# Kernel tuning notes

Hardware: AMD Instinct MI355X
Metric: run time of the kernel (lower is better)

## Reference

```python
"""One inference step of a one-layer hybrid streaming encoder trunk (chunk-causal).

Layer (pre-RMSNorm, plain residual adds):
  xn = RMSNorm(x)
  [q|k|v|u|vb|gA|gB] = xn @ w_in                    (single combined input projection)
  A = chunk-band attention (own chunk + 8 previous 64-frame chunks, learned clipped rel-pos bias per head)
  S = spatial gating unit: gelu(u) * (W_s_causal @ RMSNorm(gelu(vb)) + b_s), 128-frame chunks, 8 channel groups
  x = x + (sigmoid(gA) * (A @ w_branch_a) + sigmoid(gB) * (S @ w_branch_b)) @ w_out
  h = RMSNorm(x) @ w_up ; h = causal depthwise conv (width 3) over positions ; x = x + (gelu(h_gate) * h_val) @ w_down
Final RMSNorm.

Inputs:
  x_prompt        (BATCH, SEQ, D_MODEL)        first frames of new streams, positions 0..SEQ-1
  x_sample        (DEC_BATCH, DEC_SEQ, D_MODEL) next frames of running streams, positions PAST_LEN..PAST_LEN+DEC_SEQ-1
  cache_k/cache_v (DEPTH, DEC_BATCH, min(8*CHUNK, PAST_LEN), N_HEADS_A, HEAD_DIM)  newest attention rows
  cache_ffn_conv  (DEPTH, DEC_BATCH, CONV_W-1, 2*D_FF)  last up-projected rows of the ConvFFN
  weights (leading DEPTH axis except the final norm gain)

Returns the tuple:
  y_prompt        (BATCH, SEQ, D_MODEL)
  y_sample        (DEC_BATCH, DEC_SEQ, D_MODEL)
  new_k_prompt    (DEPTH, BATCH, min(8*CHUNK, SEQ), N_HEADS_A, HEAD_DIM)   newest K rows left by the prompt
  new_v_prompt    (DEPTH, BATCH, min(8*CHUNK, SEQ), N_HEADS_A, HEAD_DIM)
  new_k_sample    (DEPTH, DEC_BATCH, DEC_SEQ, N_HEADS_A, HEAD_DIM)        K rows of the new frames
  new_v_sample    (DEPTH, DEC_BATCH, DEC_SEQ, N_HEADS_A, HEAD_DIM)
  new_sgu_v_sample(DEPTH, DEC_BATCH, DEC_SEQ, D_SGU)                     normalised v rows of the new SGU chunk
  new_conv_prompt (DEPTH, BATCH, CONV_W-1, 2*D_FF)                       last up-projected rows (prompt)
  new_conv_sample (DEPTH, DEC_BATCH, CONV_W-1, 2*D_FF)                   updated conv buffer (sample)
"""
import jax, jax.numpy as jnp
from jax import lax

D_MODEL = 2048
BATCH = 4
SEQ = 8192
DEPTH = 1
DEC_BATCH = 32
DEC_SEQ = 16
PAST_LEN = 2048

CHUNK = 64
N_LEFT_CHUNKS = 8
KV_WINDOW = N_LEFT_CHUNKS * CHUNK
BAND = KV_WINDOW + CHUNK
D_ATTN = D_MODEL // 2
N_HEADS_A = 8
HEAD_DIM = D_ATTN // N_HEADS_A
MAX_REL = 256
D_SGU = D_MODEL // 2
N_GROUPS_B = 8
GROUP_DIM_B = D_SGU // N_GROUPS_B
SGU_CHUNK = 128
D_FF = 5632
CONV_W = 3
EPS = 1e-6
SPLITS = (D_ATTN, 2 * D_ATTN, 3 * D_ATTN, 3 * D_ATTN + D_SGU, 3 * D_ATTN + 2 * D_SGU,
          3 * D_ATTN + 2 * D_SGU + D_MODEL)
D_IN = 3 * D_ATTN + 2 * D_SGU + 2 * D_MODEL


def rms_norm(x, g):
    x32 = x.astype(jnp.float32)
    inv = lax.rsqrt(jnp.mean(x32 * x32, axis=-1, keepdims=True) + EPS)
    return (x32 * inv).astype(x.dtype) * g


def mixer_inputs(x, norm_g, w_in, sgu_norm_g):
    B, T, _ = x.shape
    xn = rms_norm(x, norm_g)
    h = xn @ w_in
    q, k, v, u, vb, ga, gb = jnp.split(h, SPLITS, axis=-1)
    heads = lambda t: t.reshape(B, T, N_HEADS_A, HEAD_DIM)
    u = jax.nn.gelu(u, approximate=False)
    vb = rms_norm(jax.nn.gelu(vb, approximate=False), sgu_norm_g)
    return heads(q), heads(k), heads(v), u, vb, ga, gb


def band_attention(q, k, v, bias, mask):
    s = jnp.einsum('bqhd,bkhd->bhqk', q, k).astype(jnp.float32) * (HEAD_DIM ** -0.5)
    s = jnp.where(mask, s + bias.astype(jnp.float32), -1e30)
    p = jax.nn.softmax(s, axis=-1).astype(v.dtype)
    return jnp.einsum('bhqk,bkhd->bqhd', p, v)


def rel_bias_lookup(rel_bias, dist):
    return rel_bias[:, jnp.clip(dist, -MAX_REL, MAX_REL) + MAX_REL]


def chunk_attention_prompt(q, k, v, rel_bias):
    B, T, H, Dh = q.shape
    nc = T // CHUNK
    pad = ((0, 0), (KV_WINDOW, 0), (0, 0), (0, 0))
    kp, vp = jnp.pad(k, pad), jnp.pad(v, pad)
    i = jnp.arange(CHUNK)[:, None]
    j = jnp.arange(BAND)[None, :]
    bias = rel_bias_lookup(rel_bias, i - j + KV_WINDOW)
    qc = q.reshape(B, nc, CHUNK, H, Dh).transpose(1, 0, 2, 3, 4)

    def one_chunk(args):
        c, q_blk = args
        start = c * CHUNK
        k_band = lax.dynamic_slice_in_dim(kp, start, BAND, axis=1)
        v_band = lax.dynamic_slice_in_dim(vp, start, BAND, axis=1)
        k_pos = start - KV_WINDOW + jnp.arange(BAND)
        mask = jnp.broadcast_to((k_pos >= 0)[None, :], (CHUNK, BAND))
        return band_attention(q_blk, k_band, v_band, bias, mask)

    out = lax.map(one_chunk, (jnp.arange(nc), qc))
    return out.transpose(1, 0, 2, 3, 4).reshape(B, T, H * Dh)


def chunk_attention_sample(q, k_new, v_new, k_cache, v_cache, rel_bias):
    B, S, H, Dh = q.shape
    L = k_cache.shape[1]
    k = jnp.concatenate([k_cache, k_new], axis=1)
    v = jnp.concatenate([v_cache, v_new], axis=1)
    q_pos = PAST_LEN + jnp.arange(S)
    k_pos = jnp.concatenate([PAST_LEN - L + jnp.arange(L), PAST_LEN + jnp.arange(S)])
    cq = q_pos[:, None] // CHUNK
    ck = k_pos[None, :] // CHUNK
    mask = (ck <= cq) & (cq - ck <= N_LEFT_CHUNKS)
    bias = rel_bias_lookup(rel_bias, q_pos[:, None] - k_pos[None, :])
    return band_attention(q, k, v, bias, mask).reshape(B, S, H * Dh)


def causal_sgu_weights(w_s):
    return w_s * jnp.tril(jnp.ones((SGU_CHUNK, SGU_CHUNK), w_s.dtype))


def sgu_prompt(u, vb, w_s, b_s):
    B, T, _ = vb.shape
    nc = T // SGU_CHUNK
    vg = vb.reshape(B, nc, SGU_CHUNK, N_GROUPS_B, GROUP_DIM_B)
    mixed = jnp.einsum('gij,bcjgd->bcigd', causal_sgu_weights(w_s), vg)
    mixed = mixed + b_s.T[None, None, :, :, None]
    return u * mixed.reshape(B, T, D_SGU)


def sgu_sample(u, vb, w_s, b_s):
    B, S, _ = vb.shape
    vg = vb.reshape(B, S, N_GROUPS_B, GROUP_DIM_B)
    w = causal_sgu_weights(w_s)[:, :S, :S]
    mixed = jnp.einsum('gij,bjgd->bigd', w, vg) + b_s[:, :S].T[None, :, :, None]
    return u * mixed.reshape(B, S, D_SGU)


def merge_branches(x, a, s, ga, gb, w_branch_a, w_branch_b, w_out):
    m = jax.nn.sigmoid(ga) * (a @ w_branch_a) + jax.nn.sigmoid(gb) * (s @ w_branch_b)
    return x + m @ w_out


def conv_ffn(x, h_hist, norm_g, w_up, conv_w, conv_b, w_down):
    T = x.shape[1]
    h = rms_norm(x, norm_g) @ w_up
    h_ext = jnp.concatenate([h_hist, h], axis=1)
    hc = conv_b + sum(conv_w[t] * h_ext[:, t:t + T] for t in range(CONV_W))
    gate, val = jnp.split(hc, 2, axis=-1)
    y = x + (jax.nn.gelu(gate, approximate=False) * val) @ w_down
    return y, h_ext[:, -(CONV_W - 1):]


def layer_prompt(x, norm_mix_g, w_in, rel_bias, sgu_norm_g, w_s, b_s, w_branch_a, w_branch_b,
                 w_out, norm_ffn_g, w_up, conv_w, conv_b, w_down):
    B, T, _ = x.shape
    q, k, v, u, vb, ga, gb = mixer_inputs(x, norm_mix_g, w_in, sgu_norm_g)
    a = chunk_attention_prompt(q, k, v, rel_bias)
    s = sgu_prompt(u, vb, w_s, b_s)
    x = merge_branches(x, a, s, ga, gb, w_branch_a, w_branch_b, w_out)
    h_hist = jnp.zeros((B, CONV_W - 1, 2 * D_FF), x.dtype)
    x, conv_state = conv_ffn(x, h_hist, norm_ffn_g, w_up, conv_w, conv_b, w_down)
    keep = min(KV_WINDOW, T)
    return x, k[:, T - keep:], v[:, T - keep:], conv_state


def layer_sample(x, k_cache, v_cache, conv_cache, norm_mix_g, w_in, rel_bias, sgu_norm_g, w_s, b_s,
                 w_branch_a, w_branch_b, w_out, norm_ffn_g, w_up, conv_w, conv_b, w_down):
    q, k, v, u, vb, ga, gb = mixer_inputs(x, norm_mix_g, w_in, sgu_norm_g)
    a = chunk_attention_sample(q, k, v, k_cache, v_cache, rel_bias)
    s = sgu_sample(u, vb, w_s, b_s)
    x = merge_branches(x, a, s, ga, gb, w_branch_a, w_branch_b, w_out)
    x, conv_state = conv_ffn(x, conv_cache, norm_ffn_g, w_up, conv_w, conv_b, w_down)
    return x, k, v, vb, conv_state


def setup_inputs(seed: int = 0) -> dict:
    key = jax.random.key(seed)
    ks = jax.random.split(key, 24)
    f32 = jnp.float32
    nrm = lambda k, shape, scale: jax.random.normal(k, shape, f32) * scale
    L = min(KV_WINDOW, PAST_LEN)
    return {
        "x_prompt": nrm(ks[0], (BATCH, SEQ, D_MODEL), 1.0),
        "x_sample": nrm(ks[1], (DEC_BATCH, DEC_SEQ, D_MODEL), 1.0),
        "cache_k": nrm(ks[2], (DEPTH, DEC_BATCH, L, N_HEADS_A, HEAD_DIM), 1.0),
        "cache_v": nrm(ks[3], (DEPTH, DEC_BATCH, L, N_HEADS_A, HEAD_DIM), 1.0),
        "cache_ffn_conv": nrm(ks[4], (DEPTH, DEC_BATCH, CONV_W - 1, 2 * D_FF), 1.0),
        "norm_mix_g": 1.0 + nrm(ks[5], (DEPTH, D_MODEL), 0.02),
        "w_in": nrm(ks[6], (DEPTH, D_MODEL, D_IN), D_MODEL ** -0.5),
        "rel_bias": nrm(ks[7], (DEPTH, N_HEADS_A, 2 * MAX_REL + 1), 0.5),
        "sgu_norm_g": 1.0 + nrm(ks[8], (DEPTH, D_SGU), 0.02),
        "w_s": nrm(ks[9], (DEPTH, N_GROUPS_B, SGU_CHUNK, SGU_CHUNK), SGU_CHUNK ** -0.5),
        "b_s": 1.0 + nrm(ks[10], (DEPTH, N_GROUPS_B, SGU_CHUNK), 0.1),
        "w_branch_a": nrm(ks[11], (DEPTH, D_ATTN, D_MODEL), D_ATTN ** -0.5),
        "w_branch_b": nrm(ks[12], (DEPTH, D_SGU, D_MODEL), D_SGU ** -0.5),
        "w_out": nrm(ks[13], (DEPTH, D_MODEL, D_MODEL), D_MODEL ** -0.5),
        "norm_ffn_g": 1.0 + nrm(ks[14], (DEPTH, D_MODEL), 0.02),
        "w_up": nrm(ks[15], (DEPTH, D_MODEL, 2 * D_FF), D_MODEL ** -0.5),
        "conv_w": nrm(ks[16], (DEPTH, CONV_W, 2 * D_FF), CONV_W ** -0.5),
        "conv_b": nrm(ks[17], (DEPTH, 2 * D_FF), 0.01),
        "w_down": nrm(ks[18], (DEPTH, D_FF, D_MODEL), D_FF ** -0.5),
        "norm_final_g": 1.0 + nrm(ks[19], (D_MODEL,), 0.02),
    }


def reference(x_prompt, x_sample, cache_k, cache_v, cache_ffn_conv, norm_mix_g, w_in, rel_bias,
              sgu_norm_g, w_s, b_s, w_branch_a, w_branch_b, w_out, norm_ffn_g, w_up, conv_w, conv_b,
              w_down, norm_final_g):
    yp, ys = x_prompt, x_sample
    nk_p, nv_p, nc_p, nk_s, nv_s, nvb_s, nc_s = [], [], [], [], [], [], []
    for l in range(DEPTH):
        lp = (norm_mix_g[l], w_in[l], rel_bias[l], sgu_norm_g[l], w_s[l], b_s[l], w_branch_a[l],
              w_branch_b[l], w_out[l], norm_ffn_g[l], w_up[l], conv_w[l], conv_b[l], w_down[l])
        yp, kp_, vp_, cp_ = layer_prompt(yp, *lp)
        ys, ks_, vs_, vbs_, cs_ = layer_sample(ys, cache_k[l], cache_v[l], cache_ffn_conv[l], *lp)
        nk_p.append(kp_); nv_p.append(vp_); nc_p.append(cp_)
        nk_s.append(ks_); nv_s.append(vs_); nvb_s.append(vbs_); nc_s.append(cs_)
    y_prompt = rms_norm(yp, norm_final_g)
    y_sample = rms_norm(ys, norm_final_g)
    new_k_prompt = jnp.stack(nk_p)
    new_v_prompt = jnp.stack(nv_p)
    new_k_sample = jnp.stack(nk_s)
    new_v_sample = jnp.stack(nv_s)
    new_sgu_v_sample = jnp.stack(nvb_s)
    new_conv_prompt = jnp.stack(nc_p)
    new_conv_sample = jnp.stack(nc_s)
    return (y_prompt, y_sample, new_k_prompt, new_v_prompt, new_k_sample, new_v_sample,
            new_sgu_v_sample, new_conv_prompt, new_conv_sample)
```

## Files before the change

### kernel.hip

```cpp
#include <hip/hip_runtime.h>
#include <hip/hip_cooperative_groups.h>
#include <cstdio>
namespace cg = cooperative_groups;

#ifndef ONE_LAUNCH
#define ONE_LAUNCH 1
#endif

#define LAS __attribute__((address_space(3)))
typedef unsigned short bf16_t;
typedef short bf16x8 __attribute__((ext_vector_type(8)));
typedef float f32x4 __attribute__((ext_vector_type(4)));
typedef float f32x2 __attribute__((ext_vector_type(2)));
typedef unsigned u32x4 __attribute__((ext_vector_type(4)));
typedef unsigned u32x2 __attribute__((ext_vector_type(2)));

namespace C {
constexpr int MP = 32768, MS = 512, M = 33280, D = 2048, DIN = 9216, DH = 1024, DFF = 5632, DFF2 = 11264, MPAD = 33344, TP = 8192;
constexpr int VTS_LD = 544;
constexpr float EPS = 1e-6f;
constexpr size_t O_Y = 0, O_KP = 68157440, O_VP = 70254592, O_KS = 72351744, O_VS = 72876032, O_SGU = 73400320, O_CP = 73924608, O_CS = 74014720;
constexpr size_t W_SS1 = 0, W_SS2 = 147456, W_SS3 = 294912, W_WSB = 442368;
constexpr size_t W_WIN = 1048576, W_WA = 38797312, W_WB = 42991616, W_WO = 47185920, W_WUP = 55574528, W_WD = 101711872;
constexpr size_t W_QB = 125829120, W_KB = 193986560, W_X1G = W_QB;
// ... 13 lines not shown
    const f32x2 av = __builtin_elementwise_abs(v), d = av * 0.2316418882f + 1.0f;
    f32x2 t; t.x = __builtin_amdgcn_rcpf(d.x); t.y = __builtin_amdgcn_rcpf(d.y);
    f32x2 q = t * 0.5307027145f + (-0.7265760135f); q = q * t + 0.7107068705f; q = q * t + (-0.142248368f); q = q * t + 0.127414796f; q = q * t;
    const f32x2 s = (v * v) * (-0.72134752044f);
    f32x2 e; e.x = __builtin_amdgcn_exp2f(s.x); e.y = __builtin_amdgcn_exp2f(s.y);
    const f32x2 m = v * (q * e), r = v - m;
    f32x2 o; o.x = v.x < 0.f ? m.x : r.x; o.y = v.y < 0.f ? m.y : r.y; return o;
}
__device__ __forceinline__ f32x4 gelu4(f32x4 v) { f32x2 a = gelu_pk((f32x2){v[0], v[1]}), b = gelu_pk((f32x2){v[2], v[3]}); return (f32x4){a.x, a.y, b.x, b.y}; }
__device__ __forceinline__ float sigmoidf_(float x) { return __builtin_amdgcn_rcpf(1.0f + __builtin_amdgcn_exp2f(-1.4426950408889634f * x)); }
__device__ __forceinline__ f32x4 sigmoid4(f32x4 v) { return (f32x4){sigmoidf_(v[0]), sigmoidf_(v[1]), sigmoidf_(v[2]), sigmoidf_(v[3])}; }
__device__ __forceinline__ float dot4(f32x4 a) { return (a[0] * a[0] + a[1] * a[1]) + (a[2] * a[2] + a[3] * a[3]); }

struct Ptrs {
    const float *x_prompt, *x_sample, *cache_k, *cache_v, *cache_conv, *norm_mix_g, *w_in, *rel_bias, *sgu_norm_g, *w_s, *b_s, *w_a, *w_b, *w_out, *norm_ffn_g, *w_up, *conv_w, *conv_b, *w_down, *norm_final_g;
    float* out; unsigned char* ws;
};
struct Params { const float* in[20]; float* out; unsigned char* ws; int ph_lo, ph_hi; };

namespace pg8 {
constexpr int BM = 256, BK = 64, HALF = 128, HTB = HALF * BK * 2, STAGE_BYTES = 8 * HTB, NXCD = 8, WGM = 4;
__device__ __forceinline__ int lds_byte(int r, int c) { const int st = (r >> 4) * 2 + (c >> 5), rr = r & 15, cc = c & 31, ob = rr * 64 + cc * 2; return st * 1024 + (ob ^ (((ob >> 9) & 1) << 5)); }
__device__ __forceinline__ void stage_rc(int b, int& R, int& Cc) { const int st = b / 1024, sb = b % 1024, swz = sb ^ (((sb >> 9) & 1) << 5); R = (st >> 1) * 16 + swz / 64; Cc = (st & 1) * 32 + (swz % 64) / 2; }
__device__ __forceinline__ int perm32(int rho) { const int n = rho >> 4, i = rho & 15; return 8 * (i >> 2) + 4 * n + (i & 3); }

struct Unit { int pm, pn, sub; };
struct Gemm { const bf16_t *A0, *A1, *A2, *A3, *B0, *B1, *B2, *B3; int K; int ldk;
    __device__ __forceinline__ const bf16_t* pa(int s) const { return s == 0 ? A0 : (s == 1 ? A1 : (s == 2 ? A2 : A3)); }
    __device__ __forceinline__ const bf16_t* pb(int s) const { return s == 0 ? B0 : (s == 1 ? B1 : (s == 2 ? B2 : B3)); } };

struct Sched {
    int pm0, nM, nN, nsub, G, c;
    __device__ __forceinline__ bool next(int i, Unit& u) const {
        const int ii = i / nsub, sub = i - ii * nsub; const int nwg = nM * nN;
        const long L = (long)ii * G + c; if (L >= nwg) return false;
        int wgid = (int)L; { const int q = nwg / NXCD, r = nwg % NXCD, xcd = wgid % NXCD, off = wgid / NXCD; wgid = (xcd < r ? xcd * (q + 1) : r * (q + 1) + (xcd - r) * q) + off; }
        const int nig = WGM * nN, gid = wgid / nig, fm = gid * WGM, gsz = (nM - fm) < WGM ? (nM - fm) : WGM;
        u.pm = pm0 + fm + ((wgid % nig) % gsz); u.pn = (wgid % nig) / gsz; u.sub = sub; return true;
    }
};

struct SchedK4 {
    int G, c;
    __device__ __forceinline__ bool next(int i, Unit& u) const { const int L = i * G + c; if (L >= 64) return false; const int tile = L >> 2; u.pm = 128 + (tile & 1); u.pn = tile >> 1; u.sub = L & 3; return true; }
};
template <class Epi, class SchedT>
__device__ __forceinline__ void gemm_phase(LAS unsigned char* lds, const Gemm g, const SchedT& S, const Epi& E) {
    const int tid = threadIdx.x, wid = __builtin_amdgcn_readfirstlane(tid >> 6), lane = tid & 63, wr = wid >> 2, wc = wid & 3, fr = lane & 15, fq = lane >> 4;
    const int K = g.ldk, nt = g.K / BK;
    unsigned voffA[2], voffB[2];
#pragma unroll
    for (int i = 0; i < 2; ++i) { int R, Cc; stage_rc(tid * 16 + i * 8192, R, Cc); const int Rb = (R & ~31) + perm32(R & 31);
        voffA[i] = (unsigned)(R * K + Cc) * 2u; voffB[i] = (unsigned)(Rb * K + Cc) * 2u; }
    const size_t kstep = (size_t)(BK * 2);
    const size_t hstep = (size_t)HALF * K * 2;
    const size_t tstep = 2 * hstep;
    const unsigned ldsw = (unsigned)wid * 1024u;
    const int aoff = lds_byte(wr * 64 + fr, fq * 8), boff = lds_byte(wc * 32 + fr, fq * 8);
#define PG8_SA(b, h) (((b) * 2 + (h)) * HTB)
#define PG8_SB(b, h) ((4 + (b) * 2 + (h)) * HTB)
#define PG8_STAGE(bufoff, gbase, voff) do { _Pragma("unroll") for (int _i = 0; _i < 2; ++_i) \
        __builtin_amdgcn_global_load_lds((const unsigned*)((const char*)(gbase) + (voff)[_i]), (LAS unsigned*)(lds + (bufoff) + ldsw + _i * 8192), 16, 0, 0); } while (0)
#define PG8_LDA(dst, b, h) do { _Pragma("unroll") for (int m = 0; m < 4; ++m) _Pragma("unroll") for (int k = 0; k < 2; ++k) dst[m][k] = *(const LAS bf16x8*)(lds + PG8_SA(b, h) + aoff + m * 2048 + k * 1024); } while (0)
#define PG8_LDB(dst, b, h) do { _Pragma("unroll") for (int n = 0; n < 2; ++n) _Pragma("unroll") for (int k = 0; k < 2; ++k) dst[n][k] = *(const LAS bf16x8*)(lds + PG8_SB(b, h) + boff + n * 2048 + k * 1024); } while (0)
#define PG8_MMA(ai, bj, At, Bt) do { __builtin_amdgcn_s_setprio(1); _Pragma("unroll") for (int m = 0; m < 4; ++m) _Pragma("unroll") for (int n = 0; n < 2; ++n) _Pragma("unroll") for (int k = 0; k < 2; ++k) \
        acc[ai][bj][m][n] = __builtin_amdgcn_mfma_f32_16x16x32_bf16(Bt[n][k], At[m][k], acc[ai][bj][m][n], 0, 0, 0); __builtin_amdgcn_s_setprio(0); } while (0)
#define PG8_WAIT_V(n) asm volatile("s_waitcnt vmcnt(" #n ")" ::: "memory")
#define PG8_WAIT_L(n) asm volatile("s_waitcnt lgkmcnt(" #n ")" ::: "memory")
#define PG8_BAR __builtin_amdgcn_s_barrier()
#define PG8_SCHED __builtin_amdgcn_sched_barrier(0)
    Unit cur, nxt; int ui = 0;
    if (!S.next(0, cur)) return;
    f32x4 acc[2][2][4][2];
#pragma unroll
    for (int a = 0; a < 2; ++a)
#pragma unroll
        for (int b = 0; b < 2; ++b)
#pragma unroll
            for (int m = 0; m < 4; ++m)
#pragma unroll
                for (int n = 0; n < 2; ++n) acc[a][b][m][n] = (f32x4){0.f, 0.f, 0.f, 0.f};
    bf16x8 At[4][2], B0[2][2], B1[2][2];
    const char* cA = (const char*)g.pa(cur.sub) + (size_t)cur.pm * tstep; const char* cB = (const char*)g.pb(cur.sub) + (size_t)cur.pn * tstep;
    PG8_STAGE(PG8_SB(0, 0), cB, voffB); PG8_STAGE(PG8_SA(0, 0), cA, voffA); PG8_STAGE(PG8_SB(0, 1), cB + hstep, voffB); PG8_STAGE(PG8_SA(0, 1), cA + hstep, voffA);
    if (wr == 1) PG8_BAR;
    PG8_WAIT_V(4); PG8_BAR;
    PG8_STAGE(PG8_SB(1, 0), cB + kstep, voffB); PG8_STAGE(PG8_SA(1, 0), cA + kstep, voffA); PG8_STAGE(PG8_SB(1, 1), cB + hstep + kstep, voffB);
    PG8_WAIT_V(6); PG8_BAR;
    for (;;) {
        const bool has_next = S.next(ui + 1, nxt);
        const char* nA = has_next ? (const char*)g.pa(nxt.sub) + (size_t)nxt.pm * tstep : cA; const char* nB = has_next ? (const char*)g.pb(nxt.sub) + (size_t)nxt.pn * tstep : cB;
        for (int t = 0; t < nt; t += 2) {
            const bool last = (t == nt - 2);
            const char* a1 = cA + (size_t)(t + 1) * kstep;
            const char* a2 = last ? nA : cA + (size_t)(t + 2) * kstep; const char* b2 = last ? nB : cB + (size_t)(t + 2) * kstep;
            const char* a3 = a2 + kstep; const char* b3 = b2 + kstep;
            PG8_LDB(B0, 0, 0); PG8_SCHED; PG8_LDA(At, 0, 0); PG8_STAGE(PG8_SA(1, 1), a1 + hstep, voffA);
            PG8_WAIT_L(8); PG8_BAR; PG8_WAIT_L(0); PG8_MMA(0, 0, At, B0); PG8_BAR; PG8_SCHED;
            PG8_LDB(B1, 0, 1); PG8_STAGE(PG8_SB(0, 0), b2, voffB);
            PG8_BAR; PG8_WAIT_L(0); PG8_MMA(0, 1, At, B1); PG8_BAR;
            PG8_LDA(At, 0, 1); PG8_STAGE(PG8_SA(0, 0), a2, voffA);
            PG8_BAR; PG8_WAIT_L(0); PG8_MMA(1, 0, At, B0); PG8_BAR; PG8_SCHED;
            PG8_STAGE(PG8_SB(0, 1), b2 + hstep, voffB);
            PG8_WAIT_V(6); PG8_BAR; PG8_MMA(1, 1, At, B1); PG8_BAR;
            PG8_LDB(B0, 1, 0); PG8_SCHED; PG8_LDA(At, 1, 0); PG8_STAGE(PG8_SA(0, 1), a2 + hstep, voffA);
            PG8_WAIT_L(8); PG8_BAR; PG8_WAIT_L(0); PG8_MMA(0, 0, At, B0); PG8_BAR; PG8_SCHED;
            PG8_LDB(B1, 1, 1); PG8_STAGE(PG8_SB(1, 0), b3, voffB);
            PG8_BAR; PG8_WAIT_L(0); PG8_MMA(0, 1, At, B1); PG8_BAR;
            PG8_LDA(At, 1, 1); PG8_STAGE(PG8_SA(1, 0), a3, voffA);
            PG8_BAR; PG8_WAIT_L(0); PG8_MMA(1, 0, At, B0); PG8_BAR; PG8_SCHED;
            PG8_STAGE(PG8_SB(1, 1), b3 + hstep, voffB);
            PG8_WAIT_V(6); PG8_BAR; PG8_MMA(1, 1, At, B1); PG8_BAR;
        }
        const bool reset = E(acc, cur, wr, wc, fr, fq);
        if (!has_next) break;
        if (reset) {
#pragma unroll
            for (int a = 0; a < 2; ++a)
#pragma unroll
                for (int b = 0; b < 2; ++b)
#pragma unroll
                    for (int m = 0; m < 4; ++m)
#pragma unroll
                        for (int n = 0; n < 2; ++n) acc[a][b][m][n] = (f32x4){0.f, 0.f, 0.f, 0.f};
        }
        cur = nxt; cA = nA; cB = nB; ++ui;
    }
    PG8_WAIT_V(0);
    if (wr == 0) PG8_BAR;
    PG8_BAR;
#undef PG8_SA
#undef PG8_SB
#undef PG8_STAGE
#undef PG8_LDA
#undef PG8_LDB
#undef PG8_MMA
#undef PG8_WAIT_V
#undef PG8_WAIT_L
#undef PG8_BAR
#undef PG8_SCHED
}
}

__device__ __forceinline__ void tstore_pair(bf16_t* base  , size_t ld, float a, float b, int e0, bool odd) {
    const float send = odd ? a : b; const float recv = __shfl_xor(send, 1);
    const float lo = odd ? recv : a, hi = odd ? b : recv;
    *(unsigned*)(base + (size_t)(odd ? e0 + 1 : e0) * ld) = cvt_pk_bf16(lo, hi);
}

struct Epi1 {
    bf16_t *qb, *kb, *vT, *vTs, *ub, *gvbT, *sg; float* ssvb; float* out;
    __device__ __forceinline__ bool operator()(f32x4 (&acc)[2][2][4][2], const pg8::Unit& u, int wr, int wc, int fr, int fq) const {
        using namespace C;
        const int pn = u.pn; const int row0 = u.pm * 256 + wr * 64 + fr; const int cl = wc * 32 + 8 * fq;
        if (pn < 8) {
            bf16_t* dst = (pn < 4) ? qb : kb; const int cb = (pn & 3) * 256 + cl;
#pragma unroll
            for (int ai = 0; ai < 2; ++ai)
#pragma unroll
                for (int m = 0; m < 4; ++m) { const int row = row0 + ai * 128 + m * 16;
#pragma unroll
                    for (int bj = 0; bj < 2; ++bj) *(u32x4*)(dst + (size_t)row * 1024 + cb + bj * 128) = pack8u(acc[ai][bj][m][0], acc[ai][bj][m][1]); }
        } else if (pn < 12) {
            const bool odd = fr & 1; const int cb = (pn & 3) * 256 + cl;
#pragma unroll
            for (int ai = 0; ai < 2; ++ai)
#pragma unroll
                for (int m = 0; m < 4; ++m) { const int row = row0 + ai * 128 + m * 16; const int rowe = row & ~1;
                    bf16_t* base; size_t ld;
                    if (row < MP) { const int b = rowe >> 13, t = rowe & 8191; base = vT + (size_t)b * 1024 * 8192 + t; ld = 8192; }
                    else { const int rs = rowe - MP; base = vTs + (size_t)(rs >> 4) * 1024 * VTS_LD + 512 + (rs & 15); ld = VTS_LD; }
#pragma unroll
                    for (int bj = 0; bj < 2; ++bj)
#pragma unroll
                        for (int n = 0; n < 2; ++n)
#pragma unroll
                            for (int e = 0; e < 4; e += 2) tstore_pair(base + (size_t)(cb + bj * 128 + 4 * n) * ld, ld, acc[ai][bj][m][n][e], acc[ai][bj][m][n][e + 1], e, odd); }
        } else if (pn < 16) {
            const int cb = (pn & 3) * 256 + cl;
#pragma unroll
            for (int ai = 0; ai < 2; ++ai)
#pragma unroll
                for (int m = 0; m < 4; ++m) { const int row = row0 + ai * 128 + m * 16;
#pragma unroll
                    for (int bj = 0; bj < 2; ++bj) *(u32x4*)(ub + (size_t)row * 1024 + cb + bj * 128) = pack8u(gelu4(acc[ai][bj][m][0]), gelu4(acc[ai][bj][m][1])); }
        } else if (pn < 20) {
            const bool odd = fr & 1; const int cb = (pn & 3) * 256 + cl;
#pragma unroll
            for (int ai = 0; ai < 2; ++ai)
#pragma unroll
                for (int m = 0; m < 4; ++m) { const int row = row0 + ai * 128 + m * 16; const int rowe = row & ~1; float ss = 0.f;
#pragma unroll
                    for (int bj = 0; bj < 2; ++bj)
#pragma unroll
                        for (int n = 0; n < 2; ++n) { const f32x4 gv = gelu4(acc[ai][bj][m][n]); ss += dot4(gv);
#pragma unroll
                            for (int e = 0; e < 4; e += 2) tstore_pair(gvbT + (size_t)(cb + bj * 128 + 4 * n) * MPAD + rowe, MPAD, gv[e], gv[e + 1], e, odd); }
                    ss += __shfl_xor(ss, 16); ss += __shfl_xor(ss, 32);
                    if (fq == 0) atomicAdd(ssvb + row, ss); }
        } else {
            const int cb = (pn - 20) * 256 + cl;
#pragma unroll
            for (int ai = 0; ai < 2; ++ai)
#pragma unroll
                for (int m = 0; m < 4; ++m) { const int row = row0 + ai * 128 + m * 16;
#pragma unroll
                    for (int bj = 0; bj < 2; ++bj) *(u32x4*)(sg + (size_t)row * 4096 + cb + bj * 128) = pack8u(acc[ai][bj][m][0], acc[ai][bj][m][1]); }
        }
        if (pn >= 4 && pn < 12 && (u.pm >= 128 || (u.pm & 31) >= 30)) {
            const int cb = (pn & 3) * 256 + cl; const bool isv = pn >= 8;
#pragma unroll
            for (int ai = 0; ai < 2; ++ai)
#pragma unroll
                for (int m = 0; m < 4; ++m) { const int row = row0 + ai * 128 + m * 16; float* o;
                    if (row < MP) { const int b = row >> 13, t = row & 8191; o = out + (isv ? O_VP : O_KP) + ((size_t)(b * 512 + (t - 7680))) * 1024 + cb; }
                    else o = out + (isv ? O_VS : O_KS) + (size_t)(row - MP) * 1024 + cb;
#pragma unroll
                    for (int bj = 0; bj < 2; ++bj) { *(f32x4*)(o + bj * 128) = acc[ai][bj][m][0]; *(f32x4*)(o + bj * 128 + 4) = acc[ai][bj][m][1]; } }
        }
        return true;
    }
};

struct Epi2 {
    const bf16_t* sg; bf16_t* mb;
    __device__ __forceinline__ bool operator()(f32x4 (&acc)[2][2][4][2], const pg8::Unit& u, int wr, int wc, int fr, int fq) const {
        const int row0 = u.pm * 256 + wr * 64 + fr; const int cb = u.pn * 256 + wc * 32 + 8 * fq;
        if (u.sub == 0) {
#pragma unroll
            for (int ai = 0; ai < 2; ++ai)
#pragma unroll
                for (int m = 0; m < 4; ++m) { const int row = row0 + ai * 128 + m * 16;
#pragma unroll
                    for (int bj = 0; bj < 2; ++bj) { const u32x4 a = *(const u32x4*)(sg + (size_t)row * 4096 + cb + bj * 128), b = *(const u32x4*)(sg + (size_t)row * 4096 + 2048 + cb + bj * 128);
#pragma unroll
                        for (int w = 0; w < 4; ++w) { const float r0 = sigmoidf_(bf_lo(a[w])) * (1.0f + __builtin_amdgcn_exp2f(-1.4426950408889634f * bf_lo(b[w]))), r1 = sigmoidf_(bf_hi(a[w])) * (1.0f + __builtin_amdgcn_exp2f(-1.4426950408889634f * bf_hi(b[w])));
                            acc[ai][bj][m][w >> 1][(w & 1) * 2] *= r0; acc[ai][bj][m][w >> 1][(w & 1) * 2 + 1] *= r1; } }
                    asm volatile("" ::: "memory"); }
            return false;
        }
#pragma unroll
        for (int ai = 0; ai < 2; ++ai)
#pragma unroll
            for (int m = 0; m < 4; ++m) { const int row = row0 + ai * 128 + m * 16;
#pragma unroll
                for (int bj = 0; bj < 2; ++bj) { const u32x4 b = *(const u32x4*)(sg + (size_t)row * 4096 + 2048 + cb + bj * 128);
                    const f32x4 g0 = sigmoid4((f32x4){bf_lo(b[0]), bf_hi(b[0]), bf_lo(b[1]), bf_hi(b[1])}), g1 = sigmoid4((f32x4){bf_lo(b[2]), bf_hi(b[2]), bf_lo(b[3]), bf_hi(b[3])});
                    *(u32x4*)(mb + (size_t)row * 2048 + cb + bj * 128) = pack8u(acc[ai][bj][m][0] * g0, acc[ai][bj][m][1] * g1); }
                asm volatile("" ::: "memory"); }
        return true;
    }
};

struct Epi3 {
    const float *xp, *xs, *gffn; float* x1; bf16_t* x1g; float* ss2;
    __device__ __forceinline__ bool operator()(f32x4 (&acc)[2][2][4][2], const pg8::Unit& u, int wr, int wc, int fr, int fq) const {
        using namespace C;
        const int row0 = u.pm * 256 + wr * 64 + fr; const int cb = u.pn * 256 + wc * 32 + 8 * fq;
        f32x4 gv[2][2];
#pragma unroll
        for (int bj = 0; bj < 2; ++bj) { gv[bj][0] = *(const f32x4*)(gffn + cb + bj * 128); gv[bj][1] = *(const f32x4*)(gffn + cb + bj * 128 + 4); }
#pragma unroll
        for (int ai = 0; ai < 2; ++ai)
#pragma unroll
            for (int m = 0; m < 4; ++m) { const int row = row0 + ai * 128 + m * 16; const float* xr = (row < MP ? xp + (size_t)row * 2048 : xs + (size_t)(row - MP) * 2048) + cb; float ss = 0.f;
#pragma unroll
                for (int bj = 0; bj < 2; ++bj) { const f32x4 v0 = acc[ai][bj][m][0] + *(const f32x4*)(xr + bj * 128), v1 = acc[ai][bj][m][1] + *(const f32x4*)(xr + bj * 128 + 4);
                    float* o = x1 + (size_t)row * 2048 + cb + bj * 128; *(f32x4*)o = v0; *(f32x4*)(o + 4) = v1; ss += dot4(v0) + dot4(v1);
                    *(u32x4*)(x1g + (size_t)row * 2048 + cb + bj * 128) = pack8u(v0 * gv[bj][0], v1 * gv[bj][1]); }
                ss += __shfl_xor(ss, 16); ss += __shfl_xor(ss, 32);
                if (fq == 0) atomicAdd(ss2 + row, ss); }
        return true;
    }
};

struct Epi4 {
    const float* ss2; bf16_t* hb; float* out; int row_lo;
    __device__ __forceinline__ bool operator()(f32x4 (&acc)[2][2][4][2], const pg8::Unit& u, int wr, int wc, int fr, int fq) const {
        using namespace C;
        const int row0 = u.pm * 256 + wr * 64 + fr; const int cb = u.pn * 256 + wc * 32 + 8 * fq;
#pragma unroll
        for (int ai = 0; ai < 2; ++ai)
#pragma unroll
            for (int m = 0; m < 4; ++m) { const int row = row0 + ai * 128 + m * 16; const float inv = __builtin_amdgcn_rsqf(ss2[row] * (1.0f / 2048.0f) + EPS);
                float* o = nullptr;
                if (row < MP) { if ((row & 8191) >= 8190) o = out + O_CP + (size_t)((row >> 13) * 2 + (row & 8191) - 8190) * DFF2 + cb; }
                else if ((row & 15) >= 14) o = out + O_CS + (size_t)(((row - MP) >> 4) * 2 + (row & 15) - 14) * DFF2 + cb;
#pragma unroll
                for (int bj = 0; bj < 2; ++bj) { const f32x4 v0 = acc[ai][bj][m][0] * inv, v1 = acc[ai][bj][m][1] * inv;
                    __builtin_nontemporal_store(pack8u(v0, v1), (u32x4*)(hb + (size_t)(row - row_lo) * DFF2 + cb + bj * 128));
                    if (o) { *(f32x4*)(o + bj * 128) = v0; *(f32x4*)(o + bj * 128 + 4) = v1; } } }
        return true;
    }
};

struct Epi5 {
    float* x1; float* ss3;
    __device__ __forceinline__ bool operator()(f32x4 (&acc)[2][2][4][2], const pg8::Unit& u, int wr, int wc, int fr, int fq) const {
        const int row0 = u.pm * 256 + wr * 64 + fr; const int cb = u.pn * 256 + wc * 32 + 8 * fq;
#pragma unroll
        for (int ai = 0; ai < 2; ++ai)
#pragma unroll
            for (int m = 0; m < 4; ++m) { const int row = row0 + ai * 128 + m * 16; float ss = 0.f;
#pragma unroll
                for (int bj = 0; bj < 2; ++bj) { float* o = x1 + (size_t)row * 2048 + cb + bj * 128;
                    const f32x4 v0 = acc[ai][bj][m][0] + *(const f32x4*)o, v1 = acc[ai][bj][m][1] + *(const f32x4*)(o + 4);
                    *(f32x4*)o = v0; *(f32x4*)(o + 4) = v1; ss += dot4(v0) + dot4(v1); }
                ss += __shfl_xor(ss, 16); ss += __shfl_xor(ss, 32);
                if (fq == 0) atomicAdd(ss3 + row, ss); }
        return true;
    }
};

struct Epi5s {
    float* x1;
    __device__ __forceinline__ bool operator()(f32x4 (&acc)[2][2][4][2], const pg8::Unit& u, int wr, int wc, int fr, int fq) const {
        const int row0 = u.pm * 256 + wr * 64 + fr; const int cb = u.pn * 256 + wc * 32 + 8 * fq;
#pragma unroll
        for (int ai = 0; ai < 2; ++ai)
#pragma unroll
            for (int m = 0; m < 4; ++m) { const int row = row0 + ai * 128 + m * 16;
#pragma unroll
                for (int bj = 0; bj < 2; ++bj) { float* o = x1 + (size_t)row * 2048 + cb + bj * 128;
#pragma unroll
                    for (int n = 0; n < 2; ++n)
#pragma unroll
                        for (int e = 0; e < 4; ++e) atomicAdd(o + 4 * n + e, acc[ai][bj][m][n][e]); } }
        return true;
    }
};

__device__ __forceinline__ void transpose_tile(const float* in, int ldi, bf16_t* out, int ldo, int r0, int c0, float* tile) {
    const int tid = threadIdx.x;
#pragma unroll
    for (int i = 0; i < 8; ++i) { const int r = (tid >> 6) + 8 * i, c = tid & 63; tile[r * 65 + c] = in[(size_t)(r0 + r) * ldi + c0 + c]; }
    __syncthreads();
    { const int c = tid >> 3, ro = (tid & 7) * 8; float v[8];
#pragma unroll
      for (int e = 0; e < 8; ++e) v[e] = tile[(ro + e) * 65 + c];
      u32x4 w = {cvt_pk_bf16(v[0], v[1]), cvt_pk_bf16(v[2], v[3]), cvt_pk_bf16(v[4], v[5]), cvt_pk_bf16(v[6], v[7])};
      *(u32x4*)(out + (size_t)(c0 + c) * ldo + r0 + ro) = w; }
    __syncthreads();
}

namespace tt { constexpr int T_IN = 32 * 144, T_A = 16 * 32, T_B = 16 * 32, T_O = 32 * 32, T_UP = 32 * 176, T_D = 88 * 32, T_CV = 32 * 8 * 16;
               constexpr int E0 = T_IN, E1 = E0 + T_A, E2 = E1 + T_B, E3 = E2 + T_O, E4 = E3 + T_UP, E5 = E4 + T_D, E6 = E5 + T_CV; }
__device__ __forceinline__ void transpose_range(const Ptrs& P, float* tile, int t_begin, int t_end, int nblk, int bidx) {
    using namespace C; using namespace tt;
    unsigned char* ws = P.ws;
    for (int t = t_begin + bidx; t < t_end; t += nblk) {
        if (t < E0)      { const int q = t;      transpose_tile(P.w_in, DIN, (bf16_t*)(ws + W_WIN), 2048, (q % 32) * 64, (q / 32) * 64, tile); }
        else if (t < E1) { const int q = t - E0; transpose_tile(P.w_a, 2048, (bf16_t*)(ws + W_WA), 1024, (q % 16) * 64, (q / 16) * 64, tile); }
        else if (t < E2) { const int q = t - E1; transpose_tile(P.w_b, 2048, (bf16_t*)(ws + W_WB), 1024, (q % 16) * 64, (q / 16) * 64, tile); }
        else if (t < E3) { const int q = t - E2; transpose_tile(P.w_out, 2048, (bf16_t*)(ws + W_WO), 2048, (q % 32) * 64, (q / 32) * 64, tile); }
        else if (t < E4) { const int q = t - E3; transpose_tile(P.w_up, DFF2, (bf16_t*)(ws + W_WUP), 2048, (q % 32) * 64, (q / 32) * 64, tile); }
        else if (t < E5) { const int q = t - E4; transpose_tile(P.w_down, 2048, (bf16_t*)(ws + W_WD), DFF, (q % 88) * 64, (q / 88) * 64, tile); }
        else             { const int q = t - E5; const int b = q >> 7, r = q & 127; transpose_tile(P.cache_v + (size_t)b * 512 * 1024, 1024, (bf16_t*)(ws + W_VTS) + (size_t)b * 1024 * VTS_LD, VTS_LD, (r & 7) * 64, (r >> 3) * 64, tile); }
    }
}

__device__ __forceinline__ void phase0(const Ptrs& P, float* tile) {
    using namespace C;
    unsigned char* ws = P.ws;
    const int tid = threadIdx.x, lane = tid & 63, wid = tid >> 6, G = gridDim.x;
    { const size_t gt = (size_t)blockIdx.x * 512 + tid, gn = (size_t)G * 512;
      float* ss = (float*)(ws + W_SS1);
      for (size_t i = gt; i < (size_t)(W_WSB / 4); i += gn) ss[i] = 0.f;
      bf16_t* gvbT = (bf16_t*)(ws + W_GVBT);
      for (size_t i = gt; i < (size_t)1024 * 64; i += gn) gvbT[(i >> 6) * MPAD + M + (i & 63)] = 0;
      bf16_t* vTs = (bf16_t*)(ws + W_VTS);
      for (size_t i = gt; i < (size_t)32 * 1024 * 16; i += gn) vTs[(i >> 4) * VTS_LD + 528 + (i & 15)] = 0;
      bf16_t* wsb = (bf16_t*)(ws + W_WSB);
      for (size_t i = gt; i < (size_t)8 * 128 * 128; i += gn) { const int ii = (int)((i >> 7) & 127), jj = (int)(i & 127); const float v = jj <= ii ? P.w_s[i] : 0.f; wsb[i] = (bf16_t)(cvt_pk_bf16(v, 0.f) & 0xffffu); } }
// ... 195 lines not shown
        u32x4 raw[NJC]; u32x2 uu[NIT];
#pragma unroll
        for (int jc = 0; jc < NJC; ++jc) raw[jc] = *(const u32x4*)(gvbT + (size_t)col * MPAD + r0 + jc * 32 + 8 * fq);
#pragma unroll
        for (int it = 0; it < NIT; ++it) uu[it] = *(const u32x2*)(ub + (size_t)(r0 + it * 16 + fr) * 1024 + cb);
        const f32x4 gain = *(const f32x4*)(P.sgu_norm_g + cb);
        bf16x8 xf[NJC];
#pragma unroll
        for (int jc = 0; jc < NJC; ++jc) {
            float x[8];
#pragma unroll
            for (int w = 0; w < 4; ++w) { x[2 * w] = bf_lo(raw[jc][w]) * inv[jc][2 * w]; x[2 * w + 1] = bf_hi(raw[jc][w]) * inv[jc][2 * w + 1]; }
            u32x4 pw = {cvt_pk_bf16(x[0], x[1]), cvt_pk_bf16(x[2], x[3]), cvt_pk_bf16(x[4], x[5]), cvt_pk_bf16(x[6], x[7])};
            xf[jc] = *reinterpret_cast<bf16x8*>(&pw);
            if (SAMPLE) { if (fq < 2) { const float gn = P.sgu_norm_g[col];
#pragma unroll
                for (int e = 0; e < 8; ++e) P.out[O_SGU + (size_t)(bs * 16 + 8 * fq + e) * 1024 + col] = x[e] * gn; } } }
#pragma unroll
        for (int it = 0; it < NIT; ++it) {
            f32x4 acc = {0.f, 0.f, 0.f, 0.f};
#pragma unroll
            for (int jc = 0; jc < NJC; ++jc) if (jc <= (it >> 1)) acc = mfma16(xf[jc], wf[it][jc], acc);
            const int row = r0 + it * 16 + fr;
            const float s0 = bf_lo(uu[it][0]) * (acc[0] * gain[0] + bsv[it]), s1 = bf_hi(uu[it][0]) * (acc[1] * gain[1] + bsv[it]), s2 = bf_lo(uu[it][1]) * (acc[2] * gain[2] + bsv[it]), s3 = bf_hi(uu[it][1]) * (acc[3] * gain[3] + bsv[it]);
            u32x2 sw = {cvt_pk_bf16(s0, s1), cvt_pk_bf16(s2, s3)};
            *(u32x2*)(sb + (size_t)row * 1024 + cb) = sw;
        }
    }
}

__device__ __forceinline__ void phase2(const Ptrs& P, LAS float* relb) {
    using namespace C;
    const int tid = threadIdx.x, lane = tid & 63, wid = __builtin_amdgcn_readfirstlane(tid >> 6), G = gridDim.x;
    for (int i = tid; i < 8 * 513; i += 512) relb[(i / 513) * 520 + (i % 513)] = P.rel_bias[i] * 1.4426950408889634f;
    __syncthreads();
    bf16_t* qb = (bf16_t*)(P.ws + W_QB); const bf16_t* kb = (const bf16_t*)(P.ws + W_KB); const bf16_t* vT = (const bf16_t*)(P.ws + W_VT); const bf16_t* vTs = (const bf16_t*)(P.ws + W_VTS);
    constexpr int N_AP = 4 * 8 * 64, N_SGU = 256, N_SGUS = 32, N_AS = 32, N_TOT = N_AP + N_SGU + N_SGUS + N_AS;
    for (int it = blockIdx.x; it < N_TOT; it += G) {
        if (it < N_AP) {
            const int cp = it & 63, h = (it >> 6) & 7, b = it >> 9;
            attn_prompt_pair(kb, vT, qb, (LAS unsigned char*)relb + ATT_LDS_OFF, relb + h * 520, b, h, cp, wid, lane, tid);
        } else if (it < N_AP + N_SGU) {
            const int q = it - N_AP; sgu_wave<false>(P, q * 128, wid, 0, lane);
        } else if (it < N_AP + N_SGU + N_SGUS) {
            const int bs = it - N_AP - N_SGU; sgu_wave<true>(P, MP + bs * 16, wid, bs, lane);
        } else {
            const int bs = it - N_AP - N_SGU - N_SGUS; attn_sample_wave(P.cache_k, kb, vTs, qb, relb + wid * 520, bs, wid, lane);
        }
    }
}

__device__ __forceinline__ void conv_phase(const Ptrs& P, int row_lo, int row_hi) {
    using namespace C;
    const int tid = threadIdx.x, lane = tid & 63, wid = tid >> 6, G = gridDim.x;
    const bf16_t* hb = (const bf16_t*)(P.ws + W_H); bf16_t* act = (bf16_t*)(P.ws + W_ACT);
    const int total = ((row_hi - row_lo) / 16) * 11;
    for (int wi = blockIdx.x * 8 + wid; wi < total; wi += G * 8) {
        const int chunk = wi / 11, slab = wi - chunk * 11; const int r0 = row_lo + chunk * 16; const int c = slab * 512 + lane * 8;
        float cw[2][3][8], cbv[2][8], h1[2][8], h2[2][8];
#pragma unroll
        for (int s = 0; s < 2; ++s) { const int cc = c + s * DFF;
#pragma unroll
            for (int k = 0; k < 3; ++k) { const f32x4 a = *(const f32x4*)(P.conv_w + (size_t)k * DFF2 + cc), b = *(const f32x4*)(P.conv_w + (size_t)k * DFF2 + cc + 4);
#pragma unroll
                for (int e = 0; e < 4; ++e) { cw[s][k][e] = a[e]; cw[s][k][4 + e] = b[e]; } }
            { const f32x4 a = *(const f32x4*)(P.conv_b + cc), b = *(const f32x4*)(P.conv_b + cc + 4);
#pragma unroll
              for (int e = 0; e < 4; ++e) { cbv[s][e] = a[e]; cbv[s][4 + e] = b[e]; } }
            if (r0 >= MP) { const float* p2 = P.cache_conv + (size_t)((r0 - MP) >> 4) * 2 * DFF2 + cc; const float* p1 = p2 + DFF2;
                const f32x4 a2 = *(const f32x4*)p2, b2 = *(const f32x4*)(p2 + 4), a1 = *(const f32x4*)p1, b1 = *(const f32x4*)(p1 + 4);
#pragma unroll
                for (int e = 0; e < 4; ++e) { h2[s][e] = a2[e]; h2[s][4 + e] = b2[e]; h1[s][e] = a1[e]; h1[s][4 + e] = b1[e]; } }
            else if ((r0 & 8191) == 0) {
#pragma unroll
                for (int e = 0; e < 8; ++e) { h2[s][e] = 0.f; h1[s][e] = 0.f; } }
            else { const u32x4 w2 = *(const u32x4*)(hb + (size_t)(r0 - 2 - row_lo) * DFF2 + cc), w1 = *(const u32x4*)(hb + (size_t)(r0 - 1 - row_lo) * DFF2 + cc);
#pragma unroll
                for (int w = 0; w < 4; ++w) { h2[s][2 * w] = bf_lo(w2[w]); h2[s][2 * w + 1] = bf_hi(w2[w]); h1[s][2 * w] = bf_lo(w1[w]); h1[s][2 * w + 1] = bf_hi(w1[w]); } }
        }
#pragma unroll 2
        for (int i = 0; i < 16; ++i) { const int row = r0 + i;
            float hc[2][8], y[2][8];
#pragma unroll
            for (int s = 0; s < 2; ++s) { const u32x4 w0 = __builtin_nontemporal_load((const u32x4*)(hb + (size_t)(row - row_lo) * DFF2 + c + s * DFF));
#pragma unroll
                for (int w = 0; w < 4; ++w) { hc[s][2 * w] = bf_lo(w0[w]); hc[s][2 * w + 1] = bf_hi(w0[w]); }
#pragma unroll
                for (int e = 0; e < 8; ++e) { y[s][e] = cbv[s][e] + cw[s][0][e] * h2[s][e] + cw[s][1][e] * h1[s][e] + cw[s][2][e] * hc[s][e]; h2[s][e] = h1[s][e]; h1[s][e] = hc[s][e]; } }
            f32x4 g0 = gelu4((f32x4){y[0][0], y[0][1], y[0][2], y[0][3]}), g1 = gelu4((f32x4){y[0][4], y[0][5], y[0][6], y[0][7]});
            const f32x4 v0 = {y[1][0], y[1][1], y[1][2], y[1][3]}, v1 = {y[1][4], y[1][5], y[1][6], y[1][7]};
            *(u32x4*)(act + (size_t)row * DFF + c) = pack8u(g0 * v0, g1 * v1);
        }
    }
}

__device__ __forceinline__ void final_phase(const Ptrs& P) {
    using namespace C;
    const int tid = threadIdx.x, lane = tid & 63, wid = tid >> 6, G = gridDim.x;
    const float* ss3 = (const float*)(P.ws + W_SS3);
    for (int row = blockIdx.x * 8 + wid; row < M; row += G * 8) {
        float* y = P.out + (size_t)row * 2048;
        f32x4 v[8];
#pragma unroll
        for (int i = 0; i < 8; ++i) v[i] = *(const f32x4*)(y + i * 256 + lane * 4);
        float ss;
        if (row >= MP) { ss = 0.f;
#pragma unroll
            for (int i = 0; i < 8; ++i) ss += dot4(v[i]);
#pragma unroll
            for (int o = 32; o >= 1; o >>= 1) ss += __shfl_xor(ss, o); }
        else ss = ss3[row];
        const float inv = __builtin_amdgcn_rsqf(ss * (1.0f / 2048.0f) + EPS);
#pragma unroll
        for (int i = 0; i < 8; ++i) { const int cc = i * 256 + lane * 4; *(f32x4*)(y + cc) = v[i] * inv * *(const f32x4*)(P.norm_final_g + cc); }
    }
}

#define XB_TMO      128
#define XB_XCNT(j)  (256  + 64 * (j))
#define XB_XSUB(j)  (1280 + 64 * (j))
#define XB_XGEN(j)  (2304 + 64 * (j))
#define XB_TOP      3328
#define XB_TOPGEN   3392
#define XCD_BAR_WORDS 3456
#define XB_SPIN_CAP (1u << 18)
constexpr size_t W_XBAR = 720896;
__device__ __forceinline__ unsigned xb_ld(unsigned* p)              { return __hip_atomic_load(p, __ATOMIC_RELAXED, __HIP_MEMORY_SCOPE_AGENT); }
__device__ __forceinline__ unsigned xb_add(unsigned* p, unsigned v) { return __hip_atomic_fetch_add(p, v, __ATOMIC_RELAXED, __HIP_MEMORY_SCOPE_AGENT); }
__device__ __forceinline__ unsigned xb_xcc_id() { return (unsigned)__builtin_amdgcn_s_getreg((3 << 11) | 20) & 0xFu; }
#define XB_SPIN(cond, bar) do { unsigned _sp = 0; while (cond) { __builtin_amdgcn_s_sleep(1); \
    if ((++_sp & 255u) == 0u) { if (xb_ld(&(bar)[XB_TMO])) break; if (_sp > XB_SPIN_CAP) { atomicAdd(&(bar)[XB_TMO], 1u); break; } } } } while (0)
struct XcdBarrier { unsigned* bar; unsigned x; volatile LAS unsigned* st; };
__device__ __forceinline__ XcdBarrier xcd_barrier_post(unsigned* bar, volatile LAS unsigned* st) {
    XcdBarrier b; b.bar = bar; b.x = xb_xcc_id(); b.st = st;
    if (threadIdx.x == 0) (void)xb_add(&bar[XB_XCNT(b.x)], 1u);
    return b;
}
__device__ __forceinline__ void xcd_barrier_complete(unsigned* bar, unsigned x, unsigned& nloc, unsigned& nx) {
    const unsigned G = gridDim.x * gridDim.y * gridDim.z;
    unsigned sum, cnt, mine, sp = 0u;
    for (;;) {
        sum = 0u; cnt = 0u; mine = 0u;
#pragma unroll
        for (unsigned j = 0; j < 16; ++j) { const unsigned c = xb_ld(&bar[XB_XCNT(j)]); sum += c; cnt += (c > 0u) ? 1u : 0u; mine = (j == x) ? c : mine; }
        if (sum == G) break;
        __builtin_amdgcn_s_sleep(1);
        if ((++sp & 255u) == 0u) { if (xb_ld(&bar[XB_TMO])) break; if (sp > XB_SPIN_CAP) { atomicAdd(&bar[XB_TMO], 1u); break; } }
    }
    nloc = mine > 0u ? mine : 1u; nx = cnt > 0u ? cnt : 1u;
}
__device__ __forceinline__ void xcd_barrier(const XcdBarrier& b) {
    asm volatile("s_waitcnt vmcnt(0)" ::: "memory");
    __syncthreads();
    if (threadIdx.x == 0) {
        unsigned* bar = b.bar;
        __builtin_amdgcn_s_waitcnt(0);
        unsigned nloc = b.st[0], nx = b.st[1];
        if (nloc == 0u) { xcd_barrier_complete(bar, b.x, nloc, nx); b.st[0] = nloc; b.st[1] = nx; }
        const unsigned old = xb_add(&bar[XB_XSUB(b.x)], 1u);
        const unsigned gen = old / nloc;
        if (old + 1u == (gen + 1u) * nloc) {
            __builtin_amdgcn_fence(__ATOMIC_RELEASE, "agent");
            asm volatile("s_waitcnt vmcnt(0)" ::: "memory");
            const unsigned og = xb_add(&bar[XB_TOP], 1u);
            const unsigned tg = og / nx;
            if (og + 1u == (tg + 1u) * nx) xb_add(&bar[XB_TOPGEN], 1u);
            else XB_SPIN(xb_ld(&bar[XB_TOPGEN]) == tg, bar);
// ... 114 lines not shown
```

Baseline: 4.982 ms.

## Restructure GEMM main-loop staging into paired MFMA phases and drop nontemporal hb accesses

Reworks the ping-pong GEMM inner loop so each phase loads both B fragments and issues two MFMA blocks per barrier pair instead of one. Global-to-LDS staging is regrouped, with B stages batched together and vmcnt waits adjusted to match. The wave-group stagger barrier moves around the epilogue so the two wave rows stay offset across tiles. Separately, the ConvFFN up-projection buffer is now written and read with normal stores and loads instead of nontemporal ones, so it can stay resident in cache between the epilogue and the conv phase. The fewer barriers per k-step reduce synchronisation overhead, but the changed wait counts risk exposing load latency or breaking correctness.

```diff
diff --git a/kernel.hip b/kernel.hip
--- a/kernel.hip
+++ b/kernel.hip
@@ -119,9 +119,9 @@
                 for (int n = 0; n < 2; ++n) acc[a][b][m][n] = (f32x4){0.f, 0.f, 0.f, 0.f};
     bf16x8 At[4][2], B0[2][2], B1[2][2];
     const char* cA = (const char*)g.pa(cur.sub) + (size_t)cur.pm * tstep; const char* cB = (const char*)g.pb(cur.sub) + (size_t)cur.pn * tstep;
-    PG8_STAGE(PG8_SB(0, 0), cB, voffB); PG8_STAGE(PG8_SA(0, 0), cA, voffA); PG8_STAGE(PG8_SB(0, 1), cB + hstep, voffB); PG8_STAGE(PG8_SA(0, 1), cA + hstep, voffA);
+    PG8_STAGE(PG8_SB(0, 0), cB, voffB); PG8_STAGE(PG8_SB(0, 1), cB + hstep, voffB); PG8_STAGE(PG8_SA(0, 0), cA, voffA); PG8_STAGE(PG8_SA(0, 1), cA + hstep, voffA);
     if (wr == 1) PG8_BAR;
-    PG8_WAIT_V(4); PG8_BAR;
+    PG8_WAIT_V(2); PG8_BAR;
     PG8_STAGE(PG8_SB(1, 0), cB + kstep, voffB); PG8_STAGE(PG8_SA(1, 0), cA + kstep, voffA); PG8_STAGE(PG8_SB(1, 1), cB + hstep + kstep, voffB);
     PG8_WAIT_V(6); PG8_BAR;
     for (;;) {
@@ -132,23 +132,16 @@
             const char* a1 = cA + (size_t)(t + 1) * kstep;
             const char* a2 = last ? nA : cA + (size_t)(t + 2) * kstep; const char* b2 = last ? nB : cB + (size_t)(t + 2) * kstep;
             const char* a3 = a2 + kstep; const char* b3 = b2 + kstep;
-            PG8_LDB(B0, 0, 0); PG8_SCHED; PG8_LDA(At, 0, 0); PG8_STAGE(PG8_SA(1, 1), a1 + hstep, voffA);
-            PG8_WAIT_L(8); PG8_BAR; PG8_WAIT_L(0); PG8_MMA(0, 0, At, B0); PG8_BAR; PG8_SCHED;
-            PG8_LDB(B1, 0, 1); PG8_STAGE(PG8_SB(0, 0), b2, voffB);
-            PG8_BAR; PG8_WAIT_L(0); PG8_MMA(0, 1, At, B1); PG8_BAR;
-            PG8_LDA(At, 0, 1); PG8_STAGE(PG8_SA(0, 0), a2, voffA);
-            PG8_BAR; PG8_WAIT_L(0); PG8_MMA(1, 0, At, B0); PG8_BAR; PG8_SCHED;
-            PG8_STAGE(PG8_SB(0, 1), b2 + hstep, voffB);
-            PG8_WAIT_V(6); PG8_BAR; PG8_MMA(1, 1, At, B1); PG8_BAR;
-            PG8_LDB(B0, 1, 0); PG8_SCHED; PG8_LDA(At, 1, 0); PG8_STAGE(PG8_SA(0, 1), a2 + hstep, voffA);
-            PG8_WAIT_L(8); PG8_BAR; PG8_WAIT_L(0); PG8_MMA(0, 0, At, B0); PG8_BAR; PG8_SCHED;
-            PG8_LDB(B1, 1, 1); PG8_STAGE(PG8_SB(1, 0), b3, voffB);
-            PG8_BAR; PG8_WAIT_L(0); PG8_MMA(0, 1, At, B1); PG8_BAR;
-            PG8_LDA(At, 1, 1); PG8_STAGE(PG8_SA(1, 0), a3, voffA);
-            PG8_BAR; PG8_WAIT_L(0); PG8_MMA(1, 0, At, B0); PG8_BAR; PG8_SCHED;
-            PG8_STAGE(PG8_SB(1, 1), b3 + hstep, voffB);
-            PG8_WAIT_V(6); PG8_BAR; PG8_MMA(1, 1, At, B1); PG8_BAR;
-        }
+            PG8_LDB(B0, 0, 0); PG8_LDB(B1, 0, 1); PG8_SCHED; PG8_LDA(At, 0, 0); PG8_STAGE(PG8_SA(1, 1), a1 + hstep, voffA);
+            PG8_WAIT_V(8); PG8_WAIT_L(0); PG8_BAR; PG8_MMA(0, 0, At, B0); PG8_MMA(0, 1, At, B1); PG8_BAR; PG8_SCHED;
+            PG8_LDA(At, 0, 1); PG8_STAGE(PG8_SB(0, 0), b2, voffB); PG8_STAGE(PG8_SB(0, 1), b2 + hstep, voffB); PG8_STAGE(PG8_SA(0, 0), a2, voffA);
+            PG8_WAIT_V(8); PG8_WAIT_L(0); PG8_BAR; PG8_MMA(1, 0, At, B0); PG8_MMA(1, 1, At, B1); PG8_BAR; PG8_SCHED;
+            PG8_LDB(B0, 1, 0); PG8_LDB(B1, 1, 1); PG8_SCHED; PG8_LDA(At, 1, 0); PG8_STAGE(PG8_SA(0, 1), a2 + hstep, voffA);
+            PG8_WAIT_V(8); PG8_WAIT_L(0); PG8_BAR; PG8_MMA(0, 0, At, B0); PG8_MMA(0, 1, At, B1); PG8_BAR; PG8_SCHED;
+            PG8_LDA(At, 1, 1); PG8_STAGE(PG8_SB(1, 0), b3, voffB); PG8_STAGE(PG8_SB(1, 1), b3 + hstep, voffB); PG8_STAGE(PG8_SA(1, 0), a3, voffA);
+            PG8_WAIT_V(8); PG8_WAIT_L(0); PG8_BAR; PG8_MMA(1, 0, At, B0); PG8_MMA(1, 1, At, B1); PG8_BAR; PG8_SCHED;
+        }
+        if (wr == 0) PG8_BAR;
         const bool reset = E(acc, cur, wr, wc, fr, fq);
         if (!has_next) break;
         if (reset) {
@@ -162,9 +155,9 @@
                         for (int n = 0; n < 2; ++n) acc[a][b][m][n] = (f32x4){0.f, 0.f, 0.f, 0.f};
         }
         cur = nxt; cA = nA; cB = nB; ++ui;
+        if (wr == 1) PG8_BAR;
     }
     PG8_WAIT_V(0);
-    if (wr == 0) PG8_BAR;
     PG8_BAR;
 #undef PG8_SA
 #undef PG8_SB
@@ -325,7 +318,7 @@
                 else if ((row & 15) >= 14) o = out + O_CS + (size_t)(((row - MP) >> 4) * 2 + (row & 15) - 14) * DFF2 + cb;
 #pragma unroll
                 for (int bj = 0; bj < 2; ++bj) { const f32x4 v0 = acc[ai][bj][m][0] * inv, v1 = acc[ai][bj][m][1] * inv;
-                    __builtin_nontemporal_store(pack8u(v0, v1), (u32x4*)(hb + (size_t)(row - row_lo) * DFF2 + cb + bj * 128));
+                    *(u32x4*)(hb + (size_t)(row - row_lo) * DFF2 + cb + bj * 128) = pack8u(v0, v1);
                     if (o) { *(f32x4*)(o + bj * 128) = v0; *(f32x4*)(o + bj * 128 + 4) = v1; } } }
         return true;
     }
@@ -687,7 +680,7 @@
         for (int i = 0; i < 16; ++i) { const int row = r0 + i;
             float hc[2][8], y[2][8];
 #pragma unroll
-            for (int s = 0; s < 2; ++s) { const u32x4 w0 = __builtin_nontemporal_load((const u32x4*)(hb + (size_t)(row - row_lo) * DFF2 + c + s * DFF));
+            for (int s = 0; s < 2; ++s) { const u32x4 w0 = *(const u32x4*)(hb + (size_t)(row - row_lo) * DFF2 + c + s * DFF);
 #pragma unroll
                 for (int w = 0; w < 4; ++w) { hc[s][2 * w] = bf_lo(w0[w]); hc[s][2 * w + 1] = bf_hi(w0[w]); }
 #pragma unroll
```

Measured after the change: 4.819 ms. -3.3%, faster.
